# Kernel tuning notes

Measured on AMD Instinct MI355X. Metric: run time of the kernel, lower is better.

Reference implementation:

```python
import jax, jax.numpy as jnp
from jax import lax
import numpy as np

D_MODEL = 1024
BATCH = 2
SEQ = 8192
DEPTH = 4

MEM_LEN = 256
D_RNN = D_MODEL
LRU_BLOCKS = 8
LRU_BW = D_RNN // LRU_BLOCKS
CONV_W = 4
LRU_C = 8.0
N_HEADS = 16
HEAD_DIM = 64
N_KV = 4
GROUP = N_HEADS // N_KV
NSA_W = N_HEADS * HEAD_DIM
KV_W = N_KV * HEAD_DIM
CMP_STRIDE = 16
CMP_LEN = 2 * CMP_STRIDE
CMP_HIDDEN = 4 * HEAD_DIM
SEL_LEN = 64
N_SELECT = 16
WINDOW = 512
Q_BLOCK = 128
MEM_HEADS = 4
MEM_HEAD_DIM = D_MODEL // MEM_HEADS
MEM_W = MEM_HEADS * MEM_HEAD_DIM
D_FF = 4 * D_MODEL
ROPE_THETA = 10000.0
EPS = 1e-6
NEG = -1e30
FORCE = 1e4

IN_SPLITS = (D_RNN, D_RNN, NSA_W, 6 * KV_W, 3 * N_HEADS, MEM_W, 3 * D_MODEL)
D_IN = sum(IN_SPLITS)
IN_OFFSETS = tuple(int(v) for v in np.cumsum(IN_SPLITS)[:-1])


def rmsnorm(x, g):
    xf = x.astype(jnp.float32)
    y = xf * lax.rsqrt(jnp.mean(xf * xf, axis=-1, keepdims=True) + EPS)
    return (y * g.astype(jnp.float32)).astype(x.dtype)


def rope(x, pos):
    hd = x.shape[-1]
    half = hd // 2
    inv = ROPE_THETA ** (-jnp.arange(half, dtype=jnp.float32) * 2.0 / hd)
    ang = pos.astype(jnp.float32)[..., None] * inv
    cos = jnp.cos(ang)[:, :, None, :]
    sin = jnp.sin(ang)[:, :, None, :]
    xf = x.astype(jnp.float32)
    x1, x2 = xf[..., :half], xf[..., half:]
    return jnp.concatenate([x1 * cos - x2 * sin, x2 * cos + x1 * sin], axis=-1).astype(x.dtype)


def masked_softmax(sc, mask):
    sc = jnp.where(mask, sc.astype(jnp.float32), NEG)
    m = jnp.max(sc, axis=-1, keepdims=True)
    p = jnp.where(mask, jnp.exp(sc - m), 0.0)
    return p / jnp.maximum(jnp.sum(p, axis=-1, keepdims=True), 1e-30)


def block_diag_linear(x, w, b):
    B_, S_, C = x.shape
    xb = x.reshape(B_, S_, LRU_BLOCKS, LRU_BW)
    return (jnp.einsum('bsnc,ncd->bsnd', xb, w) + b).reshape(B_, S_, C)


def rglru_branch(xr, yr, conv_w, conv_b, wr, br, wi, bi, lam):
    xc = lax.conv_general_dilated(
        xr, conv_w[:, None, :], window_strides=(1,), padding=[(CONV_W - 1, 0)],
        dimension_numbers=('NWC', 'WIO', 'NWC'), feature_group_count=D_RNN) + conv_b
    r = jax.nn.sigmoid(block_diag_linear(xc, wr, br))
    i = jax.nn.sigmoid(block_diag_linear(xc, wi, bi))
    log_a = -LRU_C * jax.nn.softplus(-lam.astype(jnp.float32)) * r.astype(jnp.float32)
    a = jnp.exp(log_a)
    b = jnp.sqrt(-jnp.expm1(2.0 * log_a)) * (i * xc).astype(jnp.float32)

    def combine(left, right):
        a1, b1 = left
        a2, b2 = right
        return a1 * a2, a2 * b1 + b2

    _, h = lax.associative_scan(combine, (a, b), axis=1)
    return h.astype(xr.dtype) * jax.nn.gelu(yr)


def nsa_branch(q, kv, gates, positions, cmp_pe, cmp_w1, cmp_b1, cmp_w2):
    B_, S_, _ = q.shape
    n_cmp = S_ // CMP_STRIDE - 1
    n_sel = S_ // SEL_LEN
    top_n = min(N_SELECT, n_sel)
    n_qblk = S_ // Q_BLOCK
    scale = HEAD_DIM ** -0.5

    q = rope(q.reshape(B_, S_, N_HEADS, HEAD_DIM), positions)
    q = q.reshape(B_, S_, N_KV, GROUP, HEAD_DIM).transpose(0, 2, 3, 1, 4)
    kv = kv.reshape(B_, S_, 6, N_KV, HEAD_DIM)
    k_c, v_c, k_s, v_s, k_w, v_w = [kv[:, :, j] for j in range(6)]

    def compress(t, j):
        chunks = t.reshape(B_, S_ // CMP_STRIDE, CMP_STRIDE, N_KV, HEAD_DIM)
        blocks = jnp.concatenate([chunks[:, :-1], chunks[:, 1:]], axis=2)
        blocks = blocks + cmp_pe[j][None, None, :, None, :]
        flat = blocks.transpose(0, 1, 3, 2, 4).reshape(B_, n_cmp, N_KV, CMP_LEN * HEAD_DIM)
        hid = jax.nn.gelu(flat @ cmp_w1[j] + cmp_b1[j])
        return hid @ cmp_w2[j]

    cmp_end = jnp.arange(n_cmp) * CMP_STRIDE + CMP_LEN - 1
    k_cmp = rope(compress(k_c, 0), positions[:, cmp_end]).transpose(0, 2, 1, 3)
    v_cmp = compress(v_c, 1).transpose(0, 2, 1, 3)

    k_sel = rope(k_s, positions).transpose(0, 2, 1, 3).reshape(B_, N_KV, n_sel, SEL_LEN, HEAD_DIM)
    v_sel = v_s.transpose(0, 2, 1, 3).reshape(B_, N_KV, n_sel, SEL_LEN, HEAD_DIM)
    c0 = jnp.arange(n_cmp)[:, None] * CMP_STRIDE
    s0 = jnp.arange(n_sel)[None, :] * SEL_LEN
    overlap = jnp.clip(jnp.minimum(c0 + CMP_LEN, s0 + SEL_LEN) - jnp.maximum(c0, s0), 0, None).astype(jnp.float32) / CMP_LEN

    pad = ((0, 0), (0, 0), (WINDOW, 0), (0, 0))
    k_win = jnp.pad(rope(k_w, positions).transpose(0, 2, 1, 3), pad)
    v_win = jnp.pad(v_w.transpose(0, 2, 1, 3), pad)

    g = jax.nn.sigmoid(gates.astype(jnp.float32)).reshape(B_, S_, N_KV, GROUP, 3).transpose(0, 2, 3, 1, 4)
    bi = jnp.arange(B_)[:, None, None, None]
    gi = jnp.arange(N_KV)[None, :, None, None]
    blk = jnp.arange(n_sel)

    def one_block(i):
        s = i * Q_BLOCK
        t = s + jnp.arange(Q_BLOCK)
        qb = lax.dynamic_slice_in_dim(q, s, Q_BLOCK, axis=3)
        gb = lax.dynamic_slice_in_dim(g, s, Q_BLOCK, axis=3)
        sc = jnp.einsum('bgrqd,bgcd->bgrqc', qb, k_cmp) * scale
        p_c = masked_softmax(sc, cmp_end[None, :] <= t[:, None])
        o_c = jnp.einsum('bgrqc,bgcd->bgrqd', p_c.astype(v_cmp.dtype), v_cmp)
        imp = jnp.einsum('bgrqc,cj->bgqj', p_c, overlap)
        forced = (blk[None, :] == 0) | (blk[None, :] == (t // SEL_LEN)[:, None])
        causal_blk = blk[None, :] * SEL_LEN <= t[:, None]
        imp = jnp.where(forced, FORCE, jnp.where(causal_blk, imp, -FORCE))
        _, idx = lax.top_k(imp, top_n)
        k_g = k_sel[bi, gi, idx].reshape(B_, N_KV, Q_BLOCK, top_n * SEL_LEN, HEAD_DIM)
        v_g = v_sel[bi, gi, idx].reshape(B_, N_KV, Q_BLOCK, top_n * SEL_LEN, HEAD_DIM)
        kpos = (idx[..., None] * SEL_LEN + jnp.arange(SEL_LEN)).reshape(B_, N_KV, Q_BLOCK, top_n * SEL_LEN)
        sc = jnp.einsum('bgrqd,bgqkd->bgrqk', qb, k_g) * scale
        p_s = masked_softmax(sc, (kpos <= t[:, None])[:, :, None])
        o_s = jnp.einsum('bgrqk,bgqkd->bgrqd', p_s.astype(v_g.dtype), v_g)
        k_wb = lax.dynamic_slice_in_dim(k_win, s, Q_BLOCK + WINDOW, axis=2)
        v_wb = lax.dynamic_slice_in_dim(v_win, s, Q_BLOCK + WINDOW, axis=2)
        wpos = s - WINDOW + jnp.arange(Q_BLOCK + WINDOW)
        wmask = (wpos[None, :] <= t[:, None]) & (wpos[None, :] > t[:, None] - WINDOW) & (wpos[None, :] >= 0)
        sc = jnp.einsum('bgrqd,bgkd->bgrqk', qb, k_wb) * scale
        p_w = masked_softmax(sc, wmask)
        o_w = jnp.einsum('bgrqk,bgkd->bgrqd', p_w.astype(v_wb.dtype), v_wb)
        o = gb[..., 0:1] * o_c + gb[..., 1:2] * o_s + gb[..., 2:3] * o_w
        return o.astype(q.dtype)

    out = lax.map(one_block, jnp.arange(n_qblk))
    return out.transpose(1, 0, 4, 2, 3, 5).reshape(B_, S_, NSA_W)


def memory_branch(qm, mem, ln_g, w_kv):
    B_, S_, _ = qm.shape
    M_ = mem.shape[1]
    kv = (rmsnorm(mem, ln_g) @ w_kv).reshape(B_, M_, 2, MEM_HEADS, MEM_HEAD_DIM)
    k, v = kv[:, :, 0], kv[:, :, 1]
    q = qm.reshape(B_, S_, MEM_HEADS, MEM_HEAD_DIM)
    sc = jnp.einsum('bshd,bmhd->bhsm', q, k) * (MEM_HEAD_DIM ** -0.5)
    p = jax.nn.softmax(sc.astype(jnp.float32), axis=-1)
    o = jnp.einsum('bhsm,bmhd->bshd', p.astype(v.dtype), v)
    return o.reshape(B_, S_, MEM_W)


def setup_inputs(seed: int = 0) -> dict:
    key = jax.random.key(seed)
    ks = iter(jax.random.split(key, 40))
    f32 = jnp.float32

    def nrm(shape, fan_in):
        return jax.random.normal(next(ks), shape, f32) * (fan_in ** -0.5)

    def gain(shape):
        return 1.0 + 0.05 * jax.random.normal(next(ks), shape, f32)

    def small(shape, s=0.02):
        return s * jax.random.normal(next(ks), shape, f32)

    x = jax.random.normal(next(ks), (BATCH, SEQ, D_MODEL), f32)
    mem = jax.random.normal(next(ks), (BATCH, MEM_LEN, D_MODEL), f32)
    positions = jnp.broadcast_to(jnp.arange(SEQ, dtype=jnp.int32)[None, :], (BATCH, SEQ))
    u = jax.random.uniform(next(ks), (DEPTH, D_RNN), f32, minval=0.9, maxval=0.999)
    sa = u ** (1.0 / LRU_C)
    lru_lambda = jnp.log(sa) - jnp.log1p(-sa)
    return {
        "x": x,
        "mem": mem,
        "positions": positions,
        "ln_mix_pre": gain((DEPTH, D_MODEL)),
        "w_in": nrm((DEPTH, D_MODEL, D_IN), D_MODEL),
        "conv_w": nrm((DEPTH, CONV_W, D_RNN), CONV_W),
        "conv_b": small((DEPTH, D_RNN)),
        "lru_wr": nrm((DEPTH, LRU_BLOCKS, LRU_BW, LRU_BW), LRU_BW),
        "lru_br": small((DEPTH, LRU_BLOCKS, LRU_BW)),
        "lru_wi": nrm((DEPTH, LRU_BLOCKS, LRU_BW, LRU_BW), LRU_BW),
        "lru_bi": small((DEPTH, LRU_BLOCKS, LRU_BW)),
        "lru_lambda": lru_lambda,
        "cmp_pe": small((DEPTH, 2, CMP_LEN, HEAD_DIM), 0.1),
        "cmp_w1": nrm((DEPTH, 2, CMP_LEN * HEAD_DIM, CMP_HIDDEN), CMP_LEN * HEAD_DIM),
        "cmp_b1": small((DEPTH, 2, CMP_HIDDEN)),
        "cmp_w2": nrm((DEPTH, 2, CMP_HIDDEN, HEAD_DIM), CMP_HIDDEN),
        "ln_mem": gain((DEPTH, D_MODEL)),
        "w_mem_kv": nrm((DEPTH, D_MODEL, 2 * MEM_W), D_MODEL),
        "w_br_rnn": nrm((DEPTH, D_RNN, D_MODEL), D_RNN),
        "w_br_nsa": nrm((DEPTH, NSA_W, D_MODEL), NSA_W),
        "w_br_mem": nrm((DEPTH, MEM_W, D_MODEL), MEM_W),
# ... rest of the reference not shown
```

## Files before the change

kernel.hip:

```cpp
#include <hip/hip_runtime.h>
#include <hip/hip_cooperative_groups.h>
#include <cstdint>
#include <cstdio>
namespace cg = cooperative_groups;

#define LAS __attribute__((address_space(3)))
#define DI __device__ __forceinline__
typedef unsigned short bf16_t;
typedef short bf16x8 __attribute__((ext_vector_type(8)));
typedef short s16x4 __attribute__((ext_vector_type(4)));
typedef float f32x4 __attribute__((ext_vector_type(4)));
typedef float f32x16 __attribute__((ext_vector_type(16)));
typedef float f32x2 __attribute__((ext_vector_type(2)));
typedef unsigned u32x4 __attribute__((ext_vector_type(4)));
typedef unsigned u32x2 __attribute__((ext_vector_type(2)));
typedef __bf16 bf16x2v __attribute__((ext_vector_type(2)));
typedef unsigned long long u64;

constexpr int T_ = 16384, S_ = 8192, D_ = 1024, FF_ = 4096, LDP = 8960, NLAYER = 4;
constexpr int C_XR = 0, C_YR = 1024, C_Q = 2048, C_KC = 3072, C_VC = 3328, C_KS = 3584, C_VS = 3840, C_KW = 4096, C_VW = 4352,
              C_QM = 4608, C_GM = 5632, C_GN = 8704;
constexpr float EPS = 1e-6f;
constexpr float LOG2E = 1.4426950408889634f;

// ... 341 lines not shown
        if (r < I_BR) { tr_item(pp->w_out + (size_t)l * 1024 * 1024, 1024, 32 * (r % 32), 32, 64 * (r / 32), (bf16_t*)(ws + WS_WOUT), 1024, 32 * (r % 32), scr, lane); continue; } r -= I_BR;
        if (r < I_M1) { tr_item(pp->mlp_w1 + (size_t)l * 1024 * 4096, 4096, 32 * (r % 128), 32, 64 * (r / 128), (bf16_t*)(ws + WS_WM1), 1024, 32 * (r % 128), scr, lane); continue; } r -= I_M1;
        if (r < I_M2) { tr_item(pp->mlp_w2 + (size_t)l * 4096 * 1024, 1024, 32 * (r % 32), 32, 64 * (r / 32), (bf16_t*)(ws + WS_WM2), 4096, 32 * (r % 32), scr, lane); continue; } r -= I_M2;
        if (r < I_C1) { const int j = r / 256, q = r % 256;
            tr_item(pp->cmp_w1 + ((size_t)l * 2 + j) * 2048 * 256, 256, 32 * (q % 8), 32, 64 * (q / 8), (bf16_t*)(ws + WS_WC1) + (size_t)j * 256 * 2048, 2048, 32 * (q % 8), scr, lane); continue; } r -= I_C1;
        if (r < I_C2) { const int j = r / 32, q = r % 32; const int n0 = 32 * (q % 8);
            tr_item(pp->cmp_w2 + ((size_t)l * 2 + j) * 256 * 64, 64, n0 < 64 ? n0 : 0, n0 < 64 ? 32 : 0, 64 * (q / 8), (bf16_t*)(ws + WS_WC2) + (size_t)j * 256 * 256, 256, n0, scr, lane); continue; } r -= I_C2;
        { const int ri = r / 64, q = r % 64, blk = q / 8, q2 = q % 8;
            const float* W = (ri == 0 ? pp->lru_wr : pp->lru_wi) + ((size_t)l * 8 + blk) * 128 * 128;
            tr_item(W, 128, 32 * (q2 % 4), 32, 64 * (q2 / 4), (bf16_t*)(ws + WS_WLRU), 128, blk * 256 + ri * 128 + 32 * (q2 % 4), scr, lane); }
    }
    for (int m = gw; m < 512; m += NGW) {
        const f32x4* xr = (const f32x4*)(pp->mem + (size_t)m * 1024) + lane; const f32x4* gr = (const f32x4*)(pp->ln_mem + (size_t)l * 1024) + lane;
        f32x4 v[4]; float s = 0.f;
#pragma unroll
        for (int j = 0; j < 4; ++j) { v[j] = xr[64 * j]; s += (v[j].x * v[j].x + v[j].y * v[j].y) + (v[j].z * v[j].z + v[j].w * v[j].w); }
        const float rs = 1.0f / sqrtf(wave_sum(s, lane) * (1.f / 1024.f) + EPS);
        u32x2* o8 = (u32x2*)((bf16_t*)(ws + WS_MEMN) + (size_t)m * 1024) + lane;
#pragma unroll
        for (int j = 0; j < 4; ++j) { const f32x4 g = gr[64 * j]; u32x2 w; w.x = pk2(v[j].x * rs * g.x, v[j].y * rs * g.y); w.y = pk2(v[j].z * rs * g.z, v[j].w * rs * g.w); o8[64 * j] = w; }
    }
    {
        const int gt = gw * 64 + lane;
        if (gt < 16 * 512) { const int prt = gt / 512, jn = gt % 512, j = jn / 256, n = jn % 256;
            const float* w1 = pp->cmp_w1 + ((size_t)l * 2 + j) * 2048 * 256 + n; const float* pe = pp->cmp_pe + ((size_t)l * 2 + j) * 2048;
            float s = 0.f;
            for (int k = prt * 128; k < prt * 128 + 128; ++k) s += pe[k] * w1[(size_t)k * 256];
            ((float*)(ws + WS_CBP))[gt] = s; }
    }
}

DI void row_phase(const float* xin, const float* y, const float* gpost, float* xout, const float* gnext, bf16_t* hout) {
    int tid = threadIdx.x; asm volatile("" : "+v"(tid));
    const int lane = tid & 63, wave = __builtin_amdgcn_readfirstlane(tid >> 6);
    const int G_ = opaque_s((int)gridDim.x), bx_ = opaque_s((int)blockIdx.x);
    const int gw = bx_ * 8 + wave, NGW = G_ * 8, gtid = bx_ * 512 + tid, NT = G_ * 512;
    (void)lane; (void)wave; (void)gw; (void)NGW; (void)gtid; (void)NT;
    for (int m = gw; m < T_; m += NGW) {
        const f32x4* xr = (const f32x4*)(xin + (size_t)m * 1024) + lane;
        f32x4 v[4];
#pragma unroll
        for (int j = 0; j < 4; ++j) v[j] = xr[64 * j];
        if (y) {
            const f32x4* yr = (const f32x4*)(y + (size_t)m * 1024) + lane; const f32x4* gr = (const f32x4*)gpost + lane;
            f32x4 w[4]; float s = 0.f;
#pragma unroll
            for (int j = 0; j < 4; ++j) { w[j] = yr[64 * j]; s += (w[j].x * w[j].x + w[j].y * w[j].y) + (w[j].z * w[j].z + w[j].w * w[j].w); }
            const float rs = 1.0f / sqrtf(wave_sum(s, lane) * (1.f / 1024.f) + EPS);
            f32x4* xo = (f32x4*)(xout + (size_t)m * 1024) + lane;
#pragma unroll
            for (int j = 0; j < 4; ++j) { v[j] = v[j] + w[j] * rs * gr[64 * j]; xo[64 * j] = v[j]; }
        }
        if (hout) {
            float s = 0.f;
#pragma unroll
            for (int j = 0; j < 4; ++j) s += (v[j].x * v[j].x + v[j].y * v[j].y) + (v[j].z * v[j].z + v[j].w * v[j].w);
            const float rs = 1.0f / sqrtf(wave_sum(s, lane) * (1.f / 1024.f) + EPS);
            const f32x4* gr = (const f32x4*)gnext + lane; u32x2* o8 = (u32x2*)(hout + (size_t)m * 1024) + lane;
#pragma unroll
            for (int j = 0; j < 4; ++j) { const f32x4 g = gr[64 * j]; u32x2 w; w.x = pk2(v[j].x * rs * g.x, v[j].y * rs * g.y); w.y = pk2(v[j].z * rs * g.z, v[j].w * rs * g.w); o8[64 * j] = w; }
        }
    }
}

DI void rope8(u32x4& lo, u32x4& hi, float pos, int d0, float scale) {
    unsigned* pl = (unsigned*)&lo; unsigned* ph = (unsigned*)&hi;
    float x1[8], x2[8];
#pragma unroll
    for (int e = 0; e < 4; ++e) { x1[2 * e] = bflo(pl[e]); x1[2 * e + 1] = bfhi(pl[e]); x2[2 * e] = bflo(ph[e]); x2[2 * e + 1] = bfhi(ph[e]); }
#pragma unroll
    for (int e = 0; e < 8; ++e) {
        const float inv = fexp2(-(float)(d0 + e) * 0.41524101186092029f);
        const float ang = pos * inv;
        const double rev = (double)ang * 0.15915494309189535; const float fr = (float)(rev - __builtin_rint(rev));
        const float sn = __builtin_amdgcn_sinf(fr), cs = __builtin_amdgcn_cosf(fr);
        const float a = (x1[e] * cs - x2[e] * sn) * scale, b = (x2[e] * cs + x1[e] * sn) * scale; x1[e] = a; x2[e] = b;
    }
#pragma unroll
    for (int e = 0; e < 4; ++e) { pl[e] = pk2(x1[2 * e], x1[2 * e + 1]); ph[e] = pk2(x2[2 * e], x2[2 * e + 1]); }
}

DI void postproj_phase(PP pp, int l) {
    PPOPAQ();
    int tid = threadIdx.x; asm volatile("" : "+v"(tid));
    const int lane = tid & 63, wave = __builtin_amdgcn_readfirstlane(tid >> 6);
    const int G_ = opaque_s((int)gridDim.x), bx_ = opaque_s((int)blockIdx.x);
    const int gw = bx_ * 8 + wave, NGW = G_ * 8, gtid = bx_ * 512 + tid, NT = G_ * 512;
    (void)lane; (void)wave; (void)gw; (void)NGW; (void)gtid; (void)NT;
    unsigned char* ws = pp->ws; bf16_t* PROJ = (bf16_t*)(ws + WS_PROJ);
    {
        const float* cw = pp->conv_w + (size_t)l * 4 * 1024; const float* cb = pp->conv_b + (size_t)l * 1024; bf16_t* XC = (bf16_t*)(ws + WS_XC);
        for (int i = gtid; i < T_ * 128; i += NT) { const int t = i >> 7, c8 = (i & 127) * 8, ts = t & (S_ - 1);
            float acc[8];
#pragma unroll
            for (int e = 0; e < 8; ++e) acc[e] = cb[c8 + e];
#pragma unroll
            for (int w = 0; w < 4; ++w) { if (ts - 3 + w >= 0) { const u32x4 xv = *(const u32x4*)(PROJ + (size_t)(t - 3 + w) * LDP + C_XR + c8); const unsigned* xp = (const unsigned*)&xv;
                    const f32x4 k0 = *(const f32x4*)(cw + w * 1024 + c8), k1 = *(const f32x4*)(cw + w * 1024 + c8 + 4);
                    acc[0] += k0.x * bflo(xp[0]); acc[1] += k0.y * bfhi(xp[0]); acc[2] += k0.z * bflo(xp[1]); acc[3] += k0.w * bfhi(xp[1]);
                    acc[4] += k1.x * bflo(xp[2]); acc[5] += k1.y * bfhi(xp[2]); acc[6] += k1.z * bflo(xp[3]); acc[7] += k1.w * bfhi(xp[3]); } }
            u32x4 o; o.x = pk2(acc[0], acc[1]); o.y = pk2(acc[2], acc[3]); o.z = pk2(acc[4], acc[5]); o.w = pk2(acc[6], acc[7]);
            *(u32x4*)(XC + (size_t)t * 1024 + c8) = o; }
    }
    for (int i = gtid; i < T_ * 20 * 4; i += NT) { const int t = i / 80, r = i % 80, hd = r >> 2, d0 = (r & 3) * 8;
        int col; float sc = 1.0f;
        if (hd < 16) { col = C_Q + hd * 64; sc = 0.125f * LOG2E; } else col = C_KW + (hd - 16) * 64;
        bf16_t* base = PROJ + (size_t)t * LDP + col + d0;
        u32x4 lo = *(const u32x4*)base, hi = *(const u32x4*)(base + 32);
        rope8(lo, hi, (float)pp->pos[t], d0, sc);
        *(u32x4*)base = lo; *(u32x4*)(base + 32) = hi; }
    for (int i = gtid; i < 8 * 128 * 4 * 64; i += NT) { const int ln = i & 63, sub = (i >> 6) & 3, j = (i >> 8) & 127, bg = i >> 15, b = bg >> 2, g = bg & 3;
        const int r16 = ln & 15, quad = ln >> 4, t = 64 * j + 16 * sub + r16, dl = 8 * quad;
        const bf16_t* base = PROJ + (size_t)(b * S_ + t) * LDP + C_KS + g * 64 + dl;
        u32x4 lo = *(const u32x4*)base, hi = *(const u32x4*)(base + 32);
        rope8(lo, hi, (float)pp->pos[b * S_ + t], dl, 1.0f);
        u32x4 outw;
        outw.x = pk4_fp8(bflo(lo.x), bfhi(lo.x), bflo(lo.y), bfhi(lo.y)); outw.y = pk4_fp8(bflo(lo.z), bfhi(lo.z), bflo(lo.w), bfhi(lo.w));
        outw.z = pk4_fp8(bflo(hi.x), bfhi(hi.x), bflo(hi.y), bfhi(hi.y)); outw.w = pk4_fp8(bflo(hi.z), bfhi(hi.z), bflo(hi.w), bfhi(hi.w));
        *(u32x4*)((unsigned char*)(ws + WS_KF) + (size_t)i * 16) = outw; }
    for (int i = gtid; i < 8 * 128 * 4 * 64; i += NT) { const int ln = i & 63, dsub = (i >> 6) & 3, j = (i >> 8) & 127, bg = i >> 15, b = bg >> 2, g = bg & 3;
        const int r16 = ln & 15, quad = ln >> 4;
        u32x4 outw;
#pragma unroll
        for (int kst = 0; kst < 2; ++kst) { const int key0 = 64 * j + 32 * kst + 4 * quad;
            const bf16_t* src = PROJ + (size_t)(b * S_ + key0) * LDP + C_VS + g * 64 + 16 * dsub + r16;
            float v[8];
#pragma unroll
            for (int e = 0; e < 8; ++e) v[e] = bf2f(src[(size_t)(e < 4 ? e : e + 12) * LDP]);
            const unsigned w0 = pk4_fp8(v[0], v[1], v[2], v[3]), w1 = pk4_fp8(v[4], v[5], v[6], v[7]);
            if (kst == 0) { outw.x = w0; outw.y = w1; } else { outw.z = w0; outw.w = w1; } }
        *(u32x4*)((unsigned char*)(ws + WS_VTS) + (size_t)i * 16) = outw; }
    for (int i = gtid; i < 2 * 4 * 1024 * 64; i += NT) { const int d = i & 63, t8 = (i >> 6) & 1023, g = (i >> 16) & 3, b = (i >> 18) & 1, which = 1;
        const bf16_t* src = PROJ + (size_t)(b * S_ + t8 * 8) * LDP + (which ? C_VW : C_VS) + g * 64 + d;
        unsigned short v[8];
#pragma unroll
        for (int e = 0; e < 8; ++e) v[e] = src[(size_t)e * LDP];
        u32x4 o; o.x = v[0] | ((unsigned)v[1] << 16); o.y = v[2] | ((unsigned)v[3] << 16); o.z = v[4] | ((unsigned)v[5] << 16); o.w = v[6] | ((unsigned)v[7] << 16);
        *(u32x4*)((bf16_t*)(ws + (which ? WS_VTW : WS_VTS)) + ((size_t)(b * 4 + g) * 64 + d) * S_ + t8 * 8) = o; }
    if (gtid < 512) { const float* part = (const float*)(ws + WS_CBP); float s = pp->cmp_b1[(size_t)l * 512 + gtid];
        for (int q = 0; q < 16; ++q) s += part[q * 512 + gtid];
        ((float*)(ws + WS_CBIAS))[gtid] = s; }
}

DI void lru_ab(float rp, float ip, float xc, float cl, float& a, float& bb) {
    const float la = cl * sigmoidf_(rp);
    a = fexp2(la * LOG2E);
    const float x2 = 2.0f * la;
    float om;
    if (x2 > -0.1f) om = -x2 * (1.0f + x2 * (0.5f + x2 * (0.16666667f + x2 * (0.041666668f + x2 * 0.0083333338f)))); else om = 1.0f - a * a;
    bb = sqrtf(om) * sigmoidf_(ip) * xc;
}
DI void scan_phase(PP pp, int l, int pass) {
    PPOPAQ();
    int tid = threadIdx.x; asm volatile("" : "+v"(tid));
    const int G_ = opaque_s((int)gridDim.x), bx_ = opaque_s((int)blockIdx.x);
    unsigned char* ws = pp->ws; const bf16_t* __restrict__ RI = (const bf16_t*)(ws + WS_RI); bf16_t* XC = (bf16_t*)(ws + WS_XC); const bf16_t* __restrict__ PROJ = (const bf16_t*)(ws + WS_PROJ);
    f32x2* SA = (f32x2*)(ws + WS_SCA); f32x2* SH = (f32x2*)(ws + WS_SCH);
    const int ch = 2 * tid, blk = ch >> 7, cc = ch & 127, rcol = blk * 256 + cc;
    const f32x2 lam = *(const f32x2*)(pp->lru_lambda + (size_t)l * 1024 + ch), br = *(const f32x2*)(pp->lru_br + (size_t)l * 1024 + ch), bi = *(const f32x2*)(pp->lru_bi + (size_t)l * 1024 + ch);
    float cl[2];
#pragma unroll
    for (int e = 0; e < 2; ++e) { const float ex = fexp2(-lam[e] * LOG2E);
        const float sp = (ex < 0.05f) ? ex * (1.0f - ex * (0.5f - ex * (0.33333334f - ex * (0.25f - ex * (0.2f - ex * 0.16666667f))))) : ((-lam[e] > 20.f) ? -lam[e] : 0.6931471805599453f * __builtin_amdgcn_logf(1.0f + ex));
        cl[e] = -8.0f * sp; }
    for (int u = bx_; u < 256; u += G_) { const int b = u >> 7, k = u & 127;
        const size_t row0 = (size_t)b * S_ + k * 64;
        if (pass == 0) {
            float A0 = 1.f, H0 = 0.f, A1 = 1.f, H1 = 0.f;
            for (int s8 = 0; s8 < 64; s8 += 8) { unsigned rw[8], iw[8], xw[8];
#pragma unroll
                for (int e = 0; e < 8; ++e) { const size_t row = row0 + s8 + e; rw[e] = *(const unsigned*)(RI + row * 2048 + rcol); iw[e] = *(const unsigned*)(RI + row * 2048 + rcol + 128); xw[e] = *(const unsigned*)(XC + row * 1024 + ch); }
#pragma unroll
                for (int e = 0; e < 8; ++e) { float a, bb;
                    lru_ab(bflo(rw[e]) + br[0], bflo(iw[e]) + bi[0], bflo(xw[e]), cl[0], a, bb); A0 *= a; H0 = a * H0 + bb;
                    lru_ab(bfhi(rw[e]) + br[1], bfhi(iw[e]) + bi[1], bfhi(xw[e]), cl[1], a, bb); A1 *= a; H1 = a * H1 + bb; } }
            SA[((size_t)b * 128 + k) * 512 + tid] = (f32x2){A0, A1}; SH[((size_t)b * 128 + k) * 512 + tid] = (f32x2){H0, H1};
        } else {
            float h0 = 0.f, h1 = 0.f;
            const f32x2* __restrict__ sa = SA + (size_t)b * 128 * 512 + tid; const f32x2* __restrict__ sh = SH + (size_t)b * 128 * 512 + tid;
#pragma unroll 16
            for (int q = 0; q < k; ++q) { const f32x2 a = sa[(size_t)q * 512], hh = sh[(size_t)q * 512]; h0 = a[0] * h0 + hh[0]; h1 = a[1] * h1 + hh[1]; }
            for (int s8 = 0; s8 < 64; s8 += 8) { unsigned rw[8], iw[8], xw[8], yw[8];
#pragma unroll
                for (int e = 0; e < 8; ++e) { const size_t row = row0 + s8 + e; rw[e] = *(const unsigned*)(RI + row * 2048 + rcol); iw[e] = *(const unsigned*)(RI + row * 2048 + rcol + 128); xw[e] = *(const unsigned*)(XC + row * 1024 + ch);
                    yw[e] = *(const unsigned*)(PROJ + row * LDP + C_YR + ch); }
#pragma unroll
                for (int e = 0; e < 8; ++e) { float a, bb;
                    lru_ab(bflo(rw[e]) + br[0], bflo(iw[e]) + bi[0], bflo(xw[e]), cl[0], a, bb); h0 = a * h0 + bb;
                    lru_ab(bfhi(rw[e]) + br[1], bfhi(iw[e]) + bi[1], bfhi(xw[e]), cl[1], a, bb); h1 = a * h1 + bb;
                    *(unsigned*)(XC + (row0 + s8 + e) * 1024 + ch) = pk2(h0 * gelu_tanh(bflo(yw[e])), h1 * gelu_tanh(bfhi(yw[e]))); } }
        }
    }
}

DI void memsoftmax_phase(PP pp) {
    PPOPAQ();
    int tid = threadIdx.x; asm volatile("" : "+v"(tid));
    const int lane = tid & 63, wave = __builtin_amdgcn_readfirstlane(tid >> 6);
    const int G_ = opaque_s((int)gridDim.x), bx_ = opaque_s((int)blockIdx.x);
    const int gw = bx_ * 8 + wave, NGW = G_ * 8, gtid = bx_ * 512 + tid, NT = G_ * 512;
    (void)lane; (void)wave; (void)gw; (void)NGW; (void)gtid; (void)NT;
    bf16_t* SP = (bf16_t*)(pp->ws + WS_H);
    for (int m = gw; m < T_; m += NGW) {
        u32x4* ptr = (u32x4*)(SP + (size_t)m * 1024 + lane * 16);
        u32x4 a = ptr[0], b = ptr[1]; const unsigned* pa = (const unsigned*)&a; const unsigned* pb = (const unsigned*)&b;
        float v[16];
#pragma unroll
        for (int e = 0; e < 4; ++e) { v[2 * e] = bflo(pa[e]); v[2 * e + 1] = bfhi(pa[e]); v[8 + 2 * e] = bflo(pb[e]); v[8 + 2 * e + 1] = bfhi(pb[e]); }
        float mx = v[0];
#pragma unroll
        for (int e = 1; e < 16; ++e) mx = fmaxf(mx, v[e]);
#pragma unroll
        for (int o = 1; o < 16; o <<= 1) mx = fmaxf(mx, shx(mx, o, lane));
        float s = 0.f;
#pragma unroll
        for (int e = 0; e < 16; ++e) { v[e] = fexp2(v[e] - mx); s += v[e]; }
#pragma unroll
        for (int o = 1; o < 16; o <<= 1) s += shx(s, o, lane);
        const float inv = 1.0f / s;
        u32x4 oa, ob; unsigned* qa = (unsigned*)&oa; unsigned* qb = (unsigned*)&ob;
#pragma unroll
        for (int e = 0; e < 4; ++e) { qa[e] = pk2(v[2 * e] * inv, v[2 * e + 1] * inv); qb[e] = pk2(v[8 + 2 * e] * inv, v[8 + 2 * e + 1] * inv); }
        ptr[0] = oa; ptr[1] = ob;
    }
}

DI void cmpfinal_phase(PP pp) {
    PPOPAQ();
    int tid = threadIdx.x; asm volatile("" : "+v"(tid));
    const int lane = tid & 63, wave = __builtin_amdgcn_readfirstlane(tid >> 6);
    const int G_ = opaque_s((int)gridDim.x), bx_ = opaque_s((int)blockIdx.x);
    const int gw = bx_ * 8 + wave, NGW = G_ * 8, gtid = bx_ * 512 + tid, NT = G_ * 512;
    (void)lane; (void)wave; (void)gw; (void)NGW; (void)gtid; (void)NT;
    unsigned char* ws = pp->ws; const float* CR = (const float*)(ws + WS_CRAW);
    for (int i = gtid; i < 2 * 4 * 512 * 32; i += NT) { const int d = i & 31, c = (i >> 5) & 511, bg = i >> 14, b = bg >> 2;
        const float* src = CR + ((size_t)bg * 512 + c) * 64; float x1 = src[d], x2 = src[d + 32];
        float o1 = 0.f, o2 = 0.f;
        if (c < 511) { const float pos = (float)pp->pos[b * S_ + 16 * c + 31]; const float inv = fexp2(-(float)d * 0.41524101186092029f); const float ang = pos * inv;
            const double rev = (double)ang * 0.15915494309189535; const float fr = (float)(rev - __builtin_rint(rev));
            const float sn = __builtin_amdgcn_sinf(fr), cs = __builtin_amdgcn_cosf(fr); o1 = x1 * cs - x2 * sn; o2 = x2 * cs + x1 * sn; }
        bf16_t* dst = (bf16_t*)(ws + WS_KCMP) + ((size_t)bg * 512 + c) * 64; dst[d] = (bf16_t)f2bf(o1); dst[d + 32] = (bf16_t)f2bf(o2); }
    for (int i = gtid; i < 2 * 4 * 64 * 512; i += NT) { const int c = i & 511, d = (i >> 9) & 63, bg = i >> 15;
        const float v = (c < 511) ? CR[((size_t)(8 + bg) * 512 + c) * 64 + d] : 0.f;
        ((bf16_t*)(ws + WS_VTCMP))[((size_t)bg * 64 + d) * 512 + c] = (bf16_t)f2bf(v); }
}

constexpr int KSTR = 144, VSTR = 136;
constexpr int L_K = 0, L_V = 2 * 64 * KSTR, L_IMP = L_V + 2 * 64 * VSTR, IMPSTR = 132, L_SEL = L_IMP + 64 * IMPSTR * 4, L_ATT_END = L_SEL + 64 * 16, L_OT = L_ATT_END, L_Q8 = L_OT + 65536, L_ML = L_Q8 + 16384, OSSTR = 272;
DI int crow(int r, int hi) { return (r & 3) + 8 * (r >> 2) + 4 * hi; }

struct TileSrc { const bf16_t* K; int kstr; const bf16_t* Vt; int vstr; };

template <int MODE>
DI void attn_loop(LAS unsigned char* lds, const TileSrc src, int j0, int j1, const bf16x8 (&qf)[4], f32x16 (&o)[2], float& m_run, float& l_run,
                  int tl, int t, int tb, u64 selLo, u64 selHi, int tid, int wave, int lane) {
    const int n = lane & 31, hh = lane >> 5;
    const int lrow = tid >> 3, lchunk = tid & 7;
    u32x4 kreg, vreg;
    kreg = *(const u32x4*)(src.K + (size_t)(64 * j0 + lrow) * src.kstr + lchunk * 8);
    vreg = *(const u32x4*)(src.Vt + (size_t)lrow * src.vstr + 64 * j0 + lchunk * 8);
    float carry = 0.f;
    int buf = 0;
    for (int j = j0; j <= j1; ++j) {
        LAS unsigned char* Kl = lds + L_K + buf * 64 * KSTR; LAS unsigned char* Vl = lds + L_V + buf * 64 * VSTR;
        *(LAS u32x4*)(Kl + lrow * KSTR + lchunk * 16) = kreg;
        *(LAS u32x2*)(Vl + lrow * VSTR + lchunk * 16) = (u32x2){vreg.x, vreg.y}; *(LAS u32x2*)(Vl + lrow * VSTR + lchunk * 16 + 8) = (u32x2){vreg.z, vreg.w};
        __syncthreads();
        if (j < j1) { kreg = *(const u32x4*)(src.K + (size_t)(64 * (j + 1) + lrow) * src.kstr + lchunk * 8);
                      vreg = *(const u32x4*)(src.Vt + (size_t)lrow * src.vstr + 64 * (j + 1) + lchunk * 8); }
        buf ^= 1;
        bool active = true;
        if (MODE == 2) { const bool bit = ((j < 64 ? selLo : selHi) >> (j & 63)) & 1ull; active = __ballot(bit) != 0ull; }
        if (!active) continue;
        f32x16 s[2];
#pragma unroll
        for (int u = 0; u < 2; ++u) {
#pragma unroll
            for (int e = 0; e < 16; ++e) s[u][e] = 0.f;
#pragma unroll
            for (int ks = 0; ks < 4; ++ks) { const bf16x8 kf = *(const LAS bf16x8*)(Kl + (32 * u + n) * KSTR + (ks * 16 + 8 * hh) * 2);
                s[u] = __builtin_amdgcn_mfma_f32_32x32x16_bf16(kf, qf[ks], s[u], 0, 0, 0); }
        }
        const float NEGINF = -__builtin_inff();
        if (MODE <= 1) { const int cmax = min(510, (t - 31) >> 4);
#pragma unroll
            for (int u = 0; u < 2; ++u)
#pragma unroll
                for (int e = 0; e < 16; ++e) { const int c = 64 * j + 32 * u + crow(e, hh); if (c > cmax) s[u][e] = NEGINF; }
        } else if (MODE == 2) { const bool bit = ((j < 64 ? selLo : selHi) >> (j & 63)) & 1ull; const int lim = (j == tb) ? tl : 64;
#pragma unroll
            for (int u = 0; u < 2; ++u)
#pragma unroll
                for (int e = 0; e < 16; ++e) { const int kk = 32 * u + crow(e, hh); if (!bit || kk > lim) s[u][e] = NEGINF; }
        } else {
#pragma unroll
            for (int u = 0; u < 2; ++u)
#pragma unroll
                for (int e = 0; e < 16; ++e) { const int df = t - (64 * j + 32 * u + crow(e, hh)); if ((unsigned)df >= 512u) s[u][e] = NEGINF; }
        }
        if (MODE == 1) {
            const float msafe = (m_run == NEGINF) ? 0.f : m_run;
#pragma unroll
            for (int u = 0; u < 2; ++u)
#pragma unroll
                for (int e = 0; e < 16; ++e) s[u][e] = fexp2(s[u][e] - msafe) * l_run;
            if (tb >= 16) {
// ... 200 lines not shown
        }
        {
            TileSrc src{PROJ + (size_t)b * S_ * LDP + C_KW + g * 64, LDP, (const bf16_t*)(ws + WS_VTW) + (size_t)bg * 64 * S_, S_};
            float m = -__builtin_inff(), l = 0.f;
#pragma unroll
            for (int ds = 0; ds < 2; ++ds)
#pragma unroll
                for (int e = 0; e < 16; ++e) o[ds][e] = 0.f;
            attn_loop<3>(lds, src, tb >= 8 ? tb - 8 : 0, tb, qf, o, m, l, tl, t, tb, 0ull, 0ull, tid, wave, lane);
            l += shx(l, 32, lane);
            const float f = sigmoidf_(bf2f(PROJ[((size_t)b * S_ + t) * LDP + C_GN + g * 12 + r * 3 + 2])) / (sigmoidf_(bf2f(PROJ[((size_t)b * S_ + t) * LDP + C_GN + g * 12 + r * 3])) * fmaxf(l, 1e-30f));
#pragma unroll
            for (int ds = 0; ds < 2; ++ds)
#pragma unroll
                for (int e = 0; e < 16; ++e) OT[(ds * 16 + e) * 64] += f * o[ds][e];
        }
        __syncthreads();
        {
            u64 uLo = 0ull, uHi = 0ull;
            { const LAS unsigned* sm = (const LAS unsigned*)(lds + L_SEL) + 8 * wave * 4;
#pragma unroll
              for (int i = 0; i < 8; ++i) { uLo |= (u64)sm[4 * i] | ((u64)sm[4 * i + 1] << 32); uHi |= (u64)sm[4 * i + 2] | ((u64)sm[4 * i + 3] << 32); } }
            uLo = ((u64)(unsigned)__builtin_amdgcn_readfirstlane((int)(unsigned)(uLo >> 32)) << 32) | (unsigned)__builtin_amdgcn_readfirstlane((int)(unsigned)uLo);
            uHi = ((u64)(unsigned)__builtin_amdgcn_readfirstlane((int)(unsigned)(uHi >> 32)) << 32) | (unsigned)__builtin_amdgcn_readfirstlane((int)(unsigned)uHi);
            u64 tmLo, tmHi;
            { const LAS unsigned* sm = (const LAS unsigned*)(lds + L_SEL) + (8 * wave + (lane & 7)) * 4; tmLo = (u64)sm[0] | ((u64)sm[1] << 32); tmHi = (u64)sm[2] | ((u64)sm[3] << 32); }
            LAS unsigned char* OSw = lds + wave * (32 * OSSTR); LAS unsigned char* Q8w = lds + L_Q8 + wave * 2048; LAS float* MLw = (LAS float*)(lds + L_ML) + wave * 64;
            for (int i = lane; i < 32 * OSSTR / 4; i += 64) ((LAS float*)OSw)[i] = 0.f;
            MLw[lane] = (lane < 32) ? -__builtin_inff() : 0.f;
#pragma unroll
            for (int ks = 0; ks < 4; ++ks) { const u32x4 w = __builtin_bit_cast(u32x4, qf[ks]);
                *(LAS long*)(Q8w + n * 64 + 16 * ks + 8 * hh) = mk64(pk4_fp8(bflo(w.x), bfhi(w.x), bflo(w.y), bfhi(w.y)), pk4_fp8(bflo(w.z), bfhi(w.z), bflo(w.w), bfhi(w.w))); }
            sel_gather((const unsigned char*)(ws + WS_KF) + (size_t)bg * 128 * 4096, (const unsigned char*)(ws + WS_VTS) + (size_t)bg * 128 * 4096, uLo, uHi, OSw, Q8w, MLw, tmLo, tmHi, tb, wave, lane);
        }
        if (do_store) {
            int ln2 = lane; asm volatile("" : "+v"(ln2));
            const int n2 = ln2 & 31, h2 = ln2 >> 5, t2 = t0 + 8 * wave + (n2 >> 2), r2 = n2 & 3;
            bf16_t* rowp = PROJ + ((size_t)b * S_ + t2) * LDP;
            const float gcv = sigmoidf_(bf2f(rowp[C_GN + g * 12 + r2 * 3]));
            const LAS float* MLw = (const LAS float*)(lds + L_ML) + wave * 64;
            const float fsel = sigmoidf_(bf2f(rowp[C_GN + g * 12 + r2 * 3 + 1])) / fmaxf(MLw[32 + n2], 1e-30f);
            const LAS unsigned char* OSr = lds + wave * (32 * OSSTR) + n2 * OSSTR;
            bf16_t* op = rowp + C_Q + (4 * g + r2) * 64 + 4 * h2;
#pragma unroll
            for (int ds = 0; ds < 2; ++ds)
#pragma unroll
                for (int gi = 0; gi < 4; ++gi) { const f32x4v os = *(const LAS f32x4v*)(OSr + (32 * ds + 8 * gi + 4 * h2) * 4);
                    u32x2 w; w.x = pk2(gcv * OT[(ds * 16 + 4 * gi) * 64] + fsel * os[0], gcv * OT[(ds * 16 + 4 * gi + 1) * 64] + fsel * os[1]);
                    w.y = pk2(gcv * OT[(ds * 16 + 4 * gi + 2) * 64] + fsel * os[2], gcv * OT[(ds * 16 + 4 * gi + 3) * 64] + fsel * os[3]);
                    *(u32x2*)(op + 32 * ds + 8 * gi) = w; }
        }
        __syncthreads();
    }
}

__global__ void __launch_bounds__(512, 2) fwd_megakernel(Params p) {
    extern __shared__ __attribute__((aligned(16))) unsigned char lds_raw[];
    LAS unsigned char* lds = (LAS unsigned char*)lds_raw;
    cg::grid_group grid = cg::this_grid();
    const int G = gridDim.x, bx = blockIdx.x;
    PP pp = (PP)__builtin_amdgcn_kernarg_segment_ptr();
    volatile LAS unsigned* barst = (volatile LAS unsigned*)(lds + L_BARST);
    if (threadIdx.x == 0) { barst[0] = 0u; barst[1] = 0u; (void)xb_add((unsigned*)(pp->ws + WS_BAR) + XB_XCNT(xb_xcc_id()), 1u); }
    __syncthreads();
#define GSYNC() xcd_barrier((unsigned*)(ws + WS_BAR), barst)
#define ws (pp->ws)
#define PROJ ((bf16_t*)(ws + WS_PROJ))
#define H ((bf16_t*)(ws + WS_H))
#define XC ((bf16_t*)(ws + WS_XC))
#define Y ((float*)(ws + WS_RI))
    const int BIG = 1 << 30;

#ifndef NO_PREP
    prep_phase(pp, 0, lds);
#endif
#ifndef NO_ROW
    row_phase(pp->x, nullptr, nullptr, nullptr, pp->ln_mix_pre, H);
#endif
    grid.sync();

    for (int l = 0; l < NLAYER; ++l) {
        PPOPAQ();
        using pg8::Gemm; using pg8::Sched; using pg8::EpiBf16; using pg8::EpiF32; using pg8::EpiMerge;
#ifndef NO_G1
        for (int r_ = 0; r_ < opaque_s(GREP); ++r_) {
        pg8::gemm_phase<EpiBf16>(lds, Gemm{H, (const bf16_t*)(ws + WS_WIN), 1024, 1024, 1024, 128, 128},
            Sched{64, 35, opaque_s(G), opaque_s(bx), 0, BIG, 0u, 256u * 1024 * 2, 0u, 0u, 256u * 1024 * 2, 0u}, EpiBf16{PROJ, LDP, 0, 1.0f, nullptr, 0});
        pg8::gemm_phase<EpiBf16>(lds, Gemm{(const bf16_t*)(ws + WS_MEMN), (const bf16_t*)(ws + WS_WMKV), 1024, 1024, 1024, 128, 128},
            Sched{2, 4, opaque_s(G), (opaque_s(bx) + 64) % opaque_s(G), 0, BIG, 0u, 256u * 1024 * 2, 0u, 0u, 256u * 1024 * 2, 0u}, EpiBf16{(bf16_t*)(ws + WS_KMEM), 1024, 0, 1.0f, nullptr, 0});
        pg8::gemm_phase<EpiBf16>(lds, Gemm{(const bf16_t*)(ws + WS_WMKV) + (size_t)1024 * 1024, (const bf16_t*)(ws + WS_MEMN), 1024, 1024, 1024, 128, 128},
            Sched{4, 2, opaque_s(G), (opaque_s(bx) + 48) % opaque_s(G), 0, BIG, 0u, 256u * 1024 * 2, 0u, 0u, 256u * 1024 * 2, 0u}, EpiBf16{(bf16_t*)(ws + WS_VTMEM), 512, 0, 1.0f, nullptr, 0});
        }
#endif
        GSYNC();
#ifndef NO_POST
        postproj_phase(pp, l);
#endif
        GSYNC();
#ifndef NO_G1
        for (int r_ = 0; r_ < opaque_s(GREP); ++r_) {
        pg8::gemm_phase<EpiBf16>(lds, Gemm{XC, (const bf16_t*)(ws + WS_WLRU), 1024, 128, 128, 128, 128},
            Sched{64, 8, opaque_s(G), opaque_s(bx), 0, BIG, 0u, 256u * 1024 * 2, 128u * 2, 0u, 256u * 128 * 2, 0u}, EpiBf16{(bf16_t*)(ws + WS_RI), 2048, 0, 1.0f, nullptr, 0});
        pg8::gemm_phase<EpiBf16>(lds, Gemm{PROJ, (const bf16_t*)(ws + WS_WC1), 16 * LDP, 2048, 2048, LDP * 2, 128},
            Sched{32, 1, opaque_s(G), (opaque_s(bx) + 32) % opaque_s(G), 1, BIG, 0u, 0u, 0u, 0u, 0u, 0u}, EpiBf16{(bf16_t*)(ws + WS_HID), 256, 2, 1.0f, (const float*)(ws + WS_CBIAS), 0});
        pg8::gemm_phase<EpiBf16>(lds, Gemm{PROJ, (const bf16_t*)(ws + WS_KMEM), LDP, 1024, 256, 128, 128},
            Sched{64, 4, opaque_s(G), opaque_s(bx), 0, 32, (unsigned)C_QM * 2, 256u * LDP * 2, 256u * 2, 0u, 256u * 2, 256u * 1024 * 2}, EpiBf16{H, 1024, 0, 0.0625f * LOG2E, nullptr, 0});
        }
#endif
        GSYNC();
#ifndef NO_SCAN
        scan_phase(pp, l, 0);
#if defined(DUP_SCAN0)
        scan_phase(pp, l, 0);
#endif
#endif
#ifndef NO_MSM
        memsoftmax_phase(pp);
#endif
#ifndef NO_G2
        for (int r_ = 0; r_ < opaque_s(GREP); ++r_) {
        pg8::gemm_phase<EpiF32>(lds, Gemm{(const bf16_t*)(ws + WS_HID), (const bf16_t*)(ws + WS_WC2), 256, 256, 256, 128, 128},
            Sched{32, 1, opaque_s(G), (opaque_s(bx) + 96) % opaque_s(G), 0, 16, 0u, 256u * 256 * 2, 0u, 0u, 0u, 256u * 256 * 2}, EpiF32{(float*)(ws + WS_CRAW), 64, 64});
        }
#endif
        GSYNC();
#ifndef NO_SCAN
        scan_phase(pp, l, 1);
#endif
#ifndef NO_CMPF
        cmpfinal_phase(pp);
#endif
#ifndef NO_G1
        for (int r_ = 0; r_ < opaque_s(GREP); ++r_) {
        pg8::gemm_phase<EpiBf16>(lds, Gemm{H, (const bf16_t*)(ws + WS_VTMEM), 1024, 512, 256, 128, 128},
            Sched{64, 4, opaque_s(G), opaque_s(bx), 0, 32, 0u, 256u * 1024 * 2, 256u * 2, 0u, 256u * 512 * 2, 256u * 2}, EpiBf16{PROJ, LDP, 0, 1.0f, nullptr, C_QM});
        }
#endif
        GSYNC();
#ifndef NO_ATT
#if defined(DUP_ATT)
        attn_phase(pp, lds, opaque_s(0) != 0);
        __syncthreads();
#endif
        attn_phase(pp, lds, true);
#endif
        GSYNC();
#ifndef NO_G3
        for (int r_ = 0; r_ < opaque_s(GREP); ++r_) {
        pg8::gemm_phase<EpiMerge>(lds, Gemm{XC, (const bf16_t*)(ws + WS_WBRA), 1024, 1024, 1024, 128, 128},
            Sched{64, 4, opaque_s(G), opaque_s(bx), 0, BIG, 0u, 256u * 1024 * 2, 0u, 0u, 256u * 1024 * 2, 0u}, EpiMerge{PROJ + C_GM, LDP, Y, H, 0});
        pg8::gemm_phase<EpiMerge>(lds, Gemm{PROJ + C_Q, (const bf16_t*)(ws + WS_WBRB), LDP, 1024, 1024, 128, 128},
            Sched{64, 4, opaque_s(G), opaque_s(bx), 0, BIG, 0u, 256u * LDP * 2, 0u, 0u, 256u * 1024 * 2, 0u}, EpiMerge{PROJ + C_GM + 1024, LDP, Y, H, 1});
        pg8::gemm_phase<EpiMerge>(lds, Gemm{PROJ + C_QM, (const bf16_t*)(ws + WS_WBRC), LDP, 1024, 1024, 128, 128},
            Sched{64, 4, opaque_s(G), opaque_s(bx), 0, BIG, 0u, 256u * LDP * 2, 0u, 0u, 256u * 1024 * 2, 0u}, EpiMerge{PROJ + C_GM + 2048, LDP, Y, H, 2});
        }
#endif
        GSYNC();
#ifndef NO_G2
        for (int r_ = 0; r_ < opaque_s(GREP); ++r_) {
        pg8::gemm_phase<EpiF32>(lds, Gemm{H, (const bf16_t*)(ws + WS_WOUT), 1024, 1024, 1024, 128, 128},
            Sched{64, 4, opaque_s(G), opaque_s(bx), 0, BIG, 0u, 256u * 1024 * 2, 0u, 0u, 256u * 1024 * 2, 0u}, EpiF32{Y, 1024, 1024});
        }
#endif
        GSYNC();
#ifndef NO_ROW
        row_phase((l == 0) ? pp->x : pp->out, Y, pp->ln_mix_post + (size_t)l * 1024, pp->out, pp->ln_mlp_pre + (size_t)l * 1024, H);
#endif
        GSYNC();
#ifndef NO_G1
        for (int r_ = 0; r_ < opaque_s(GREP); ++r_) {
        pg8::gemm_phase<EpiBf16>(lds, Gemm{H, (const bf16_t*)(ws + WS_WM1), 1024, 1024, 1024, 128, 128},
            Sched{64, 16, opaque_s(G), opaque_s(bx), 0, BIG, 0u, 256u * 1024 * 2, 0u, 0u, 256u * 1024 * 2, 0u}, EpiBf16{PROJ, FF_, 1, 1.0f, nullptr, 0});
        }
#endif
        GSYNC();
#ifndef NO_G2
        for (int r_ = 0; r_ < opaque_s(GREP); ++r_) {
        pg8::gemm_phase<EpiF32>(lds, Gemm{PROJ, (const bf16_t*)(ws + WS_WM2), FF_, FF_, FF_, 128, 128},
            Sched{64, 4, opaque_s(G), opaque_s(bx), 0, BIG, 0u, 256u * FF_ * 2, 0u, 0u, 256u * FF_ * 2, 0u}, EpiF32{Y, 1024, 1024});
        }
#endif
        GSYNC();
#ifndef NO_ROW
        row_phase(pp->out, Y, pp->ln_mlp_post + (size_t)l * 1024, pp->out, (l + 1 < NLAYER) ? pp->ln_mix_pre + (size_t)(l + 1) * 1024 : nullptr, (l + 1 < NLAYER) ? H : nullptr);
#endif
#ifndef NO_PREP
        if (l + 1 < NLAYER) prep_phase(pp, l + 1, lds);
#if defined(DUP_PREP)
        if (l + 1 < NLAYER) prep_phase(pp, l + 1, lds);
// ... 38 lines not shown
```

Before: 6.999 ms.

## Overlap compressor GEMM with postproj phase and register-block conv, scan, softmax loops

With a 256-block grid, the first 32 blocks skip the elementwise postproj phase and instead run the compressed-KV first-layer GEMM concurrently, removing it from the following phase. The compressor bias reduction moves to a separate phase at layer start so the GEMM can consume it before the sync. The depthwise conv now computes 8 consecutive timesteps per thread from 11 loaded rows instead of reloading 4 rows per output. The scan prefix loop and memory softmax batch their loads into registers for more memory-level parallelism. This adds register pressure and makes the schedule depend on the grid size being exactly 256.

```diff
diff --git a/kernel.hip b/kernel.hip
--- a/kernel.hip
+++ b/kernel.hip
@@ -447,25 +447,34 @@
 
 DI void postproj_phase(PP pp, int l) {
     PPOPAQ();
+    if (opaque_s((int)blockIdx.x) < 32 && gridDim.x == 256) return;
     int tid = threadIdx.x; asm volatile("" : "+v"(tid));
     const int lane = tid & 63, wave = __builtin_amdgcn_readfirstlane(tid >> 6);
     const int G_ = opaque_s((int)gridDim.x), bx_ = opaque_s((int)blockIdx.x);
-    const int gw = bx_ * 8 + wave, NGW = G_ * 8, gtid = bx_ * 512 + tid, NT = G_ * 512;
+    const bool shr = (G_ == 256); const int gw = bx_ * 8 + wave, NGW = G_ * 8, gtid = (shr ? bx_ - 32 : bx_) * 512 + tid, NT = (shr ? G_ - 32 : G_) * 512;
     (void)lane; (void)wave; (void)gw; (void)NGW; (void)gtid; (void)NT;
     unsigned char* ws = pp->ws; bf16_t* PROJ = (bf16_t*)(ws + WS_PROJ);
     {
         const float* cw = pp->conv_w + (size_t)l * 4 * 1024; const float* cb = pp->conv_b + (size_t)l * 1024; bf16_t* XC = (bf16_t*)(ws + WS_XC);
-        for (int i = gtid; i < T_ * 128; i += NT) { const int t = i >> 7, c8 = (i & 127) * 8, ts = t & (S_ - 1);
-            float acc[8];
-#pragma unroll
-            for (int e = 0; e < 8; ++e) acc[e] = cb[c8 + e];
-#pragma unroll
-            for (int w = 0; w < 4; ++w) { if (ts - 3 + w >= 0) { const u32x4 xv = *(const u32x4*)(PROJ + (size_t)(t - 3 + w) * LDP + C_XR + c8); const unsigned* xp = (const unsigned*)&xv;
-                    const f32x4 k0 = *(const f32x4*)(cw + w * 1024 + c8), k1 = *(const f32x4*)(cw + w * 1024 + c8 + 4);
+        for (int i = gtid; i < (T_ / 8) * 128; i += NT) { const int tb8 = (i >> 7) * 8, c8 = (i & 127) * 8, ts0 = tb8 & (S_ - 1);
+            u32x4 xr[11];
+#pragma unroll
+            for (int w = 0; w < 11; ++w) { const int tt = tb8 - 3 + w; const bool okr = ts0 - 3 + w >= 0; const u32x4 ld = *(const u32x4*)(PROJ + (size_t)(okr ? tt : tb8) * LDP + C_XR + c8);
+                xr[w] = okr ? ld : (u32x4){0u, 0u, 0u, 0u}; }
+            f32x4 kw[4][2];
+#pragma unroll
+            for (int w = 0; w < 4; ++w) { kw[w][0] = *(const f32x4*)(cw + w * 1024 + c8); kw[w][1] = *(const f32x4*)(cw + w * 1024 + c8 + 4); }
+            const f32x4 b0 = *(const f32x4*)(cb + c8), b1 = *(const f32x4*)(cb + c8 + 4);
+#pragma unroll
+            for (int r = 0; r < 8; ++r) {
+                float acc[8] = {b0.x, b0.y, b0.z, b0.w, b1.x, b1.y, b1.z, b1.w};
+#pragma unroll
+                for (int w = 0; w < 4; ++w) { const unsigned* xp = (const unsigned*)&xr[r + w]; const f32x4 k0 = kw[w][0], k1 = kw[w][1];
                     acc[0] += k0.x * bflo(xp[0]); acc[1] += k0.y * bfhi(xp[0]); acc[2] += k0.z * bflo(xp[1]); acc[3] += k0.w * bfhi(xp[1]);
-                    acc[4] += k1.x * bflo(xp[2]); acc[5] += k1.y * bfhi(xp[2]); acc[6] += k1.z * bflo(xp[3]); acc[7] += k1.w * bfhi(xp[3]); } }
-            u32x4 o; o.x = pk2(acc[0], acc[1]); o.y = pk2(acc[2], acc[3]); o.z = pk2(acc[4], acc[5]); o.w = pk2(acc[6], acc[7]);
-            *(u32x4*)(XC + (size_t)t * 1024 + c8) = o; }
+                    acc[4] += k1.x * bflo(xp[2]); acc[5] += k1.y * bfhi(xp[2]); acc[6] += k1.z * bflo(xp[3]); acc[7] += k1.w * bfhi(xp[3]); }
+                u32x4 o; o.x = pk2(acc[0], acc[1]); o.y = pk2(acc[2], acc[3]); o.z = pk2(acc[4], acc[5]); o.w = pk2(acc[6], acc[7]);
+                *(u32x4*)(XC + (size_t)(tb8 + r) * 1024 + c8) = o; }
+        }
     }
     for (int i = gtid; i < T_ * 20 * 4; i += NT) { const int t = i / 80, r = i % 80, hd = r >> 2, d0 = (r & 3) * 8;
         int col; float sc = 1.0f;
@@ -502,9 +511,13 @@
         for (int e = 0; e < 8; ++e) v[e] = src[(size_t)e * LDP];
         u32x4 o; o.x = v[0] | ((unsigned)v[1] << 16); o.y = v[2] | ((unsigned)v[3] << 16); o.z = v[4] | ((unsigned)v[5] << 16); o.w = v[6] | ((unsigned)v[7] << 16);
         *(u32x4*)((bf16_t*)(ws + (which ? WS_VTW : WS_VTS)) + ((size_t)(b * 4 + g) * 64 + d) * S_ + t8 * 8) = o; }
-    if (gtid < 512) { const float* part = (const float*)(ws + WS_CBP); float s = pp->cmp_b1[(size_t)l * 512 + gtid];
-        for (int q = 0; q < 16; ++q) s += part[q * 512 + gtid];
-        ((float*)(ws + WS_CBIAS))[gtid] = s; }
+}
+DI void cbias_phase(PP pp, int l) {
+    PPOPAQ();
+    int tid = threadIdx.x; asm volatile("" : "+v"(tid));
+    if (opaque_s((int)blockIdx.x) == 0) { unsigned char* ws = pp->ws; const float* part = (const float*)(ws + WS_CBP); float s = pp->cmp_b1[(size_t)l * 512 + tid];
+        for (int q = 0; q < 16; ++q) s += part[q * 512 + tid];
+        ((float*)(ws + WS_CBIAS))[tid] = s; }
 }
 
 DI void lru_ab(float rp, float ip, float xc, float cl, float& a, float& bb) {
@@ -543,8 +556,11 @@
         } else {
             float h0 = 0.f, h1 = 0.f;
             const f32x2* __restrict__ sa = SA + (size_t)b * 128 * 512 + tid; const f32x2* __restrict__ sh = SH + (size_t)b * 128 * 512 + tid;
-#pragma unroll 16
-            for (int q = 0; q < k; ++q) { const f32x2 a = sa[(size_t)q * 512], hh = sh[(size_t)q * 512]; h0 = a[0] * h0 + hh[0]; h1 = a[1] * h1 + hh[1]; }
+            for (int q0 = 0; q0 < k; q0 += 16) { f32x2 av[16], hv[16];
+#pragma unroll
+                for (int e = 0; e < 16; ++e) { const int qq = (q0 + e < k) ? q0 + e : q0; av[e] = sa[(size_t)qq * 512]; hv[e] = sh[(size_t)qq * 512]; }
+#pragma unroll
+                for (int e = 0; e < 16; ++e) if (q0 + e < k) { h0 = av[e][0] * h0 + hv[e][0]; h1 = av[e][1] * h1 + hv[e][1]; } }
             for (int s8 = 0; s8 < 64; s8 += 8) { unsigned rw[8], iw[8], xw[8], yw[8];
 #pragma unroll
                 for (int e = 0; e < 8; ++e) { const size_t row = row0 + s8 + e; rw[e] = *(const unsigned*)(RI + row * 2048 + rcol); iw[e] = *(const unsigned*)(RI + row * 2048 + rcol + 128); xw[e] = *(const unsigned*)(XC + row * 1024 + ch);
@@ -566,27 +582,32 @@
     const int gw = bx_ * 8 + wave, NGW = G_ * 8, gtid = bx_ * 512 + tid, NT = G_ * 512;
     (void)lane; (void)wave; (void)gw; (void)NGW; (void)gtid; (void)NT;
     bf16_t* SP = (bf16_t*)(pp->ws + WS_H);
-    for (int m = gw; m < T_; m += NGW) {
-        u32x4* ptr = (u32x4*)(SP + (size_t)m * 1024 + lane * 16);
-        u32x4 a = ptr[0], b = ptr[1]; const unsigned* pa = (const unsigned*)&a; const unsigned* pb = (const unsigned*)&b;
-        float v[16];
-#pragma unroll
-        for (int e = 0; e < 4; ++e) { v[2 * e] = bflo(pa[e]); v[2 * e + 1] = bfhi(pa[e]); v[8 + 2 * e] = bflo(pb[e]); v[8 + 2 * e + 1] = bfhi(pb[e]); }
-        float mx = v[0];
-#pragma unroll
-        for (int e = 1; e < 16; ++e) mx = fmaxf(mx, v[e]);
-#pragma unroll
-        for (int o = 1; o < 16; o <<= 1) mx = fmaxf(mx, shx(mx, o, lane));
-        float s = 0.f;
-#pragma unroll
-        for (int e = 0; e < 16; ++e) { v[e] = fexp2(v[e] - mx); s += v[e]; }
-#pragma unroll
-        for (int o = 1; o < 16; o <<= 1) s += shx(s, o, lane);
-        const float inv = 1.0f / s;
-        u32x4 oa, ob; unsigned* qa = (unsigned*)&oa; unsigned* qb = (unsigned*)&ob;
-#pragma unroll
-        for (int e = 0; e < 4; ++e) { qa[e] = pk2(v[2 * e] * inv, v[2 * e + 1] * inv); qb[e] = pk2(v[8 + 2 * e] * inv, v[8 + 2 * e + 1] * inv); }
-        ptr[0] = oa; ptr[1] = ob;
+    for (int m0 = gw; m0 < T_; m0 += 4 * NGW) {
+        u32x4 av[4], bv[4];
+#pragma unroll
+        for (int r = 0; r < 4; ++r) { const int m = (m0 + r * NGW < T_) ? m0 + r * NGW : m0; const u32x4* ptr = (const u32x4*)(SP + (size_t)m * 1024 + lane * 16); av[r] = ptr[0]; bv[r] = ptr[1]; }
+#pragma unroll
+        for (int r = 0; r < 4; ++r) {
+            const unsigned* pa = (const unsigned*)&av[r]; const unsigned* pb = (const unsigned*)&bv[r];
+            float v[16];
+#pragma unroll
+            for (int e = 0; e < 4; ++e) { v[2 * e] = bflo(pa[e]); v[2 * e + 1] = bfhi(pa[e]); v[8 + 2 * e] = bflo(pb[e]); v[8 + 2 * e + 1] = bfhi(pb[e]); }
+            float mx = v[0];
+#pragma unroll
+            for (int e = 1; e < 16; ++e) mx = fmaxf(mx, v[e]);
+#pragma unroll
+            for (int o = 1; o < 16; o <<= 1) mx = fmaxf(mx, shx(mx, o, lane));
+            float sm = 0.f;
+#pragma unroll
+            for (int e = 0; e < 16; ++e) { v[e] = fexp2(v[e] - mx); sm += v[e]; }
+#pragma unroll
+            for (int o = 1; o < 16; o <<= 1) sm += shx(sm, o, lane);
+            const float inv = 1.0f / sm;
+            u32x4 oa, ob; unsigned* qa = (unsigned*)&oa; unsigned* qb = (unsigned*)&ob;
+#pragma unroll
+            for (int e = 0; e < 4; ++e) { qa[e] = pk2(v[2 * e] * inv, v[2 * e + 1] * inv); qb[e] = pk2(v[8 + 2 * e] * inv, v[8 + 2 * e + 1] * inv); }
+            if (m0 + r * NGW < T_) { u32x4* ptr = (u32x4*)(SP + (size_t)(m0 + r * NGW) * 1024 + lane * 16); ptr[0] = oa; ptr[1] = ob; }
+        }
     }
 }
 
@@ -953,6 +974,7 @@
     for (int l = 0; l < NLAYER; ++l) {
         PPOPAQ();
         using pg8::Gemm; using pg8::Sched; using pg8::EpiBf16; using pg8::EpiF32; using pg8::EpiMerge;
+        cbias_phase(pp, l);
 #ifndef NO_G1
         for (int r_ = 0; r_ < opaque_s(GREP); ++r_) {
         pg8::gemm_phase<EpiBf16>(lds, Gemm{H, (const bf16_t*)(ws + WS_WIN), 1024, 1024, 1024, 128, 128},
@@ -967,15 +989,24 @@
 #ifndef NO_POST
         postproj_phase(pp, l);
 #endif
+#ifndef NO_G1
+        if (opaque_s(G) == 256) {
+        pg8::gemm_phase<EpiBf16>(lds, Gemm{PROJ, (const bf16_t*)(ws + WS_WC1), 16 * LDP, 2048, 2048, LDP * 2, 128},
+            Sched{32, 1, opaque_s(G), opaque_s(bx), 1, BIG, 0u, 0u, 0u, 0u, 0u, 0u}, EpiBf16{(bf16_t*)(ws + WS_HID), 256, 2, 1.0f, (const float*)(ws + WS_CBIAS), 0});
+        }
+#endif
         GSYNC();
 #ifndef NO_G1
         for (int r_ = 0; r_ < opaque_s(GREP); ++r_) {
+        if (opaque_s(G) != 256) {
+        pg8::gemm_phase<EpiBf16>(lds, Gemm{PROJ, (const bf16_t*)(ws + WS_WC1), 16 * LDP, 2048, 2048, LDP * 2, 128},
+            Sched{32, 1, opaque_s(G), opaque_s(bx), 1, BIG, 0u, 0u, 0u, 0u, 0u, 0u}, EpiBf16{(bf16_t*)(ws + WS_HID), 256, 2, 1.0f, (const float*)(ws + WS_CBIAS), 0});
+        }
+        const int G224 = opaque_s(G), c224 = opaque_s(bx);
         pg8::gemm_phase<EpiBf16>(lds, Gemm{XC, (const bf16_t*)(ws + WS_WLRU), 1024, 128, 128, 128, 128},
-            Sched{64, 8, opaque_s(G), opaque_s(bx), 0, BIG, 0u, 256u * 1024 * 2, 128u * 2, 0u, 256u * 128 * 2, 0u}, EpiBf16{(bf16_t*)(ws + WS_RI), 2048, 0, 1.0f, nullptr, 0});
-        pg8::gemm_phase<EpiBf16>(lds, Gemm{PROJ, (const bf16_t*)(ws + WS_WC1), 16 * LDP, 2048, 2048, LDP * 2, 128},
-            Sched{32, 1, opaque_s(G), (opaque_s(bx) + 32) % opaque_s(G), 1, BIG, 0u, 0u, 0u, 0u, 0u, 0u}, EpiBf16{(bf16_t*)(ws + WS_HID), 256, 2, 1.0f, (const float*)(ws + WS_CBIAS), 0});
+            Sched{64, 8, G224, c224, 0, BIG, 0u, 256u * 1024 * 2, 128u * 2, 0u, 256u * 128 * 2, 0u}, EpiBf16{(bf16_t*)(ws + WS_RI), 2048, 0, 1.0f, nullptr, 0});
         pg8::gemm_phase<EpiBf16>(lds, Gemm{PROJ, (const bf16_t*)(ws + WS_KMEM), LDP, 1024, 256, 128, 128},
-            Sched{64, 4, opaque_s(G), opaque_s(bx), 0, 32, (unsigned)C_QM * 2, 256u * LDP * 2, 256u * 2, 0u, 256u * 2, 256u * 1024 * 2}, EpiBf16{H, 1024, 0, 0.0625f * LOG2E, nullptr, 0});
+            Sched{64, 4, G224, c224, 0, 32, (unsigned)C_QM * 2, 256u * LDP * 2, 256u * 2, 0u, 256u * 2, 256u * 1024 * 2}, EpiBf16{H, 1024, 0, 0.0625f * LOG2E, nullptr, 0});
         }
 #endif
         GSYNC();
```

Result: faster. 6.768 ms (-3.3%).
